# Kernel tuning notes

Hardware: AMD Instinct MI355X
Metric: run time of the kernel (lower is better)

The kernel has to match this reference:

```python
"""Hybrid conditioned decoder trunk: 4 layers, each with a parallel-head-group token mixer
(windowed stick-breaking attention | multi-scale causal pooling | chunked causal spatial-gating MLP)
followed by a dense SwiGLU FFN. Both sub-layers are adaLN-modulated by a per-sequence
conditioning vector c.

Inputs:  x (BATCH, SEQ, D_MODEL) float32, c (BATCH, D_MODEL) float32, stacked per-layer params.
Output:  (BATCH, SEQ, D_MODEL) float32.
"""
import jax, jax.numpy as jnp
from jax import lax
import numpy as np

D_MODEL = 1024
BATCH = 8
SEQ = 8192
DEPTH = 4

HEAD_DIM = 64
SB_WIDTH = D_MODEL // 2
SB_HEADS = SB_WIDTH // HEAD_DIM
Q_BLOCK = 128
SB_WINDOW = 512
KV_SPAN = SB_WINDOW + Q_BLOCK
POOL_WIDTH = D_MODEL // 4
POOL_WINDOWS = (2, 4, 8, 16)
POOL_GROUPS = len(POOL_WINDOWS)
POOL_GROUP_DIM = POOL_WIDTH // POOL_GROUPS
SG_WIDTH = D_MODEL // 4
SG_HEADS = 4
SG_HEAD_DIM = SG_WIDTH // SG_HEADS
CHUNK = 128
MIX_WIDTH = SB_WIDTH + POOL_WIDTH + SG_WIDTH
IN_WIDTH = 3 * SB_WIDTH + POOL_WIDTH + 2 * SG_WIDTH
SPLITS = tuple(int(i) for i in np.cumsum([SB_WIDTH, SB_WIDTH, SB_WIDTH, POOL_WIDTH, SG_WIDTH]))
D_FF = -(-8 * D_MODEL // (3 * 256)) * 256
N_MOD = 6
EPS = 1e-6


def rmsnorm(x, g):
    xf = x.astype(jnp.float32)
    y = xf * lax.rsqrt(jnp.mean(xf * xf, axis=-1, keepdims=True) + EPS)
    return (y * g.astype(jnp.float32)).astype(x.dtype)


def layernorm(x, g):
    xf = x.astype(jnp.float32)
    mu = jnp.mean(xf, axis=-1, keepdims=True)
    var = jnp.mean(jnp.square(xf - mu), axis=-1, keepdims=True)
    return ((xf - mu) * lax.rsqrt(var + EPS) * g.astype(jnp.float32)).astype(x.dtype)


def stick_breaking_attention(q, k, v):
    b, s, h, d = q.shape
    nb = s // Q_BLOCK
    qb = q.reshape(b, nb, Q_BLOCK, h, d).transpose(1, 0, 2, 3, 4)
    pad = ((0, 0), (SB_WINDOW, 0), (0, 0), (0, 0))
    kp = jnp.pad(k.astype(jnp.float32), pad)
    vp = jnp.pad(v.astype(jnp.float32), pad)
    scale = d ** -0.5

    def one_block(args):
        q_blk, i = args
        start = i * Q_BLOCK
        k_blk = lax.dynamic_slice_in_dim(kp, start, KV_SPAN, axis=1)
        v_blk = lax.dynamic_slice_in_dim(vp, start, KV_SPAN, axis=1)
        q_pos = i * Q_BLOCK + jnp.arange(Q_BLOCK)
        key_pos = i * Q_BLOCK - SB_WINDOW + jnp.arange(KV_SPAN)
        valid = ((key_pos[None, :] < q_pos[:, None])
                 & (key_pos[None, :] >= q_pos[:, None] - SB_WINDOW)
                 & (key_pos[None, :] >= 0))
        z = jnp.einsum('bqhd,bkhd->bhqk', q_blk.astype(jnp.float32), k_blk) * scale
        log_rest = jnp.where(valid, jax.nn.log_sigmoid(-z), 0.0)
        later = lax.cumsum(log_rest, axis=3, reverse=True) - log_rest
        w = jnp.where(valid, jnp.exp(log_rest + z + later), 0.0)
        return jnp.einsum('bhqk,bkhd->bqhd', w, v_blk)

    out = lax.map(one_block, (qb, jnp.arange(nb)))
    return out.transpose(1, 0, 2, 3, 4).reshape(b, s, h * d).astype(q.dtype)


def multiscale_pool(p, w_pool, pool_scale):
    b, s, _ = p.shape
    pg = p.astype(jnp.float32).reshape(b, s, POOL_GROUPS, POOL_GROUP_DIM)
    maxw = max(POOL_WINDOWS)
    csp = jnp.pad(jnp.cumsum(pg, axis=1), ((0, 0), (maxw, 0), (0, 0), (0, 0)))
    pos = jnp.arange(s)
    outs = []
    for g, w in enumerate(POOL_WINDOWS):
        window_sum = csp[:, maxw:, g] - csp[:, maxw - w:maxw - w + s, g]
        count = jnp.minimum(pos + 1, w).astype(jnp.float32)[None, :, None]
        outs.append(window_sum / count - pg[:, :, g])
    pooled = jnp.stack(outs, axis=2)
    mixed = jnp.einsum('bsgc,gce->bsge', pooled, w_pool.astype(jnp.float32))
    return (mixed.reshape(b, s, POOL_WIDTH) * pool_scale).astype(p.dtype)


def chunked_spatial_gating(u, vg, sg_norm, w_s, b_s):
    b, s, _ = u.shape
    n = s // CHUNK
    u = jax.nn.gelu(u)
    vn = layernorm(jax.nn.gelu(vg), sg_norm)
    vh = vn.reshape(b, n, CHUNK, SG_HEADS, SG_HEAD_DIM)
    causal = jnp.tril(jnp.ones((CHUNK, CHUNK), dtype=bool))
    ws = jnp.where(causal[None], w_s, 0.0)
    mixed = jnp.einsum('hts,bnshd->bnthd', ws, vh) + b_s.T[None, None, :, :, None]
    return u * mixed.reshape(b, s, SG_WIDTH)


def setup_inputs(seed: int = 0) -> dict:
    key = jax.random.key(seed)
    ks = jax.random.split(key, 20)
    f32 = jnp.float32
    nrm = lambda k, shape, s: jax.random.normal(k, shape, f32) * s
    return {
        'x': nrm(ks[0], (BATCH, SEQ, D_MODEL), 1.0),
        'c': nrm(ks[1], (BATCH, D_MODEL), 1.0),
        'w_ada': nrm(ks[2], (DEPTH, D_MODEL, N_MOD * D_MODEL), 0.5 * D_MODEL ** -0.5),
        'b_ada': nrm(ks[3], (DEPTH, N_MOD * D_MODEL), 0.02),
        'norm_mix_in': 1.0 + nrm(ks[4], (DEPTH, D_MODEL), 0.02),
        'w_in': nrm(ks[5], (DEPTH, D_MODEL, IN_WIDTH), D_MODEL ** -0.5),
        'w_pool': nrm(ks[6], (DEPTH, POOL_GROUPS, POOL_GROUP_DIM, POOL_GROUP_DIM), POOL_GROUP_DIM ** -0.5),
        'pool_scale': 1.0 + nrm(ks[7], (DEPTH, POOL_WIDTH), 0.1),
        'sg_norm': 1.0 + nrm(ks[8], (DEPTH, SG_WIDTH), 0.02),
        'w_s': nrm(ks[9], (DEPTH, SG_HEADS, CHUNK, CHUNK), CHUNK ** -0.5),
        'b_s': 1.0 + nrm(ks[10], (DEPTH, SG_HEADS, CHUNK), 0.02),
        'mix_norm': 1.0 + nrm(ks[11], (DEPTH, MIX_WIDTH), 0.02),
        'w_out': nrm(ks[12], (DEPTH, MIX_WIDTH, D_MODEL), MIX_WIDTH ** -0.5),
        'norm_ffn_in': 1.0 + nrm(ks[13], (DEPTH, D_MODEL), 0.02),
        'w_gate_up': nrm(ks[14], (DEPTH, D_MODEL, 2 * D_FF), D_MODEL ** -0.5),
        'w_down': nrm(ks[15], (DEPTH, D_FF, D_MODEL), D_FF ** -0.5),
        'final_norm': 1.0 + nrm(ks[16], (D_MODEL,), 0.02),
    }


def reference(x, c, w_ada, b_ada, norm_mix_in, w_in, w_pool, pool_scale, sg_norm, w_s, b_s,
              mix_norm, w_out, norm_ffn_in, w_gate_up, w_down, final_norm):
    b, s, _ = x.shape
    c_act = jax.nn.silu(c)
    for l in range(DEPTH):
        mod = (c_act @ w_ada[l] + b_ada[l])[:, None, :]
        sh1, sc1, g1, sh2, sc2, g2 = jnp.split(mod, N_MOD, axis=-1)

        h = rmsnorm(x, norm_mix_in[l]) * (1.0 + sc1) + sh1
        proj = h @ w_in[l]
        q, k, v, p, u, vg = jnp.split(proj, SPLITS, axis=-1)
        a_out = stick_breaking_attention(q.reshape(b, s, SB_HEADS, HEAD_DIM),
                                         k.reshape(b, s, SB_HEADS, HEAD_DIM),
                                         v.reshape(b, s, SB_HEADS, HEAD_DIM))
        p_out = multiscale_pool(p, w_pool[l], pool_scale[l])
        g_out = chunked_spatial_gating(u, vg, sg_norm[l], w_s[l], b_s[l])
        mn = mix_norm[l]
        merged = jnp.concatenate([
            rmsnorm(a_out, mn[:SB_WIDTH]),
            rmsnorm(p_out, mn[SB_WIDTH:SB_WIDTH + POOL_WIDTH]),
            rmsnorm(g_out, mn[SB_WIDTH + POOL_WIDTH:]),
        ], axis=-1)
        x = x + g1 * (merged @ w_out[l])

        h2 = rmsnorm(x, norm_ffn_in[l]) * (1.0 + sc2) + sh2
        gate, up = jnp.split(h2 @ w_gate_up[l], 2, axis=-1)
        x = x + g2 * ((jax.nn.silu(gate) * up) @ w_down[l])
    return rmsnorm(x, final_norm)
```

## Files before the change

### kernel.hip

```cpp
#include <hip/hip_runtime.h>
#include <hip/hip_cooperative_groups.h>
#include <cstdio>
#include <cstdint>
namespace cg = cooperative_groups;
#ifndef MK_MAX_STEP
#define MK_MAX_STEP 100
#define MK_PRO_MASK 7
#endif
#ifndef MK_ONE_LAUNCH
#define MK_ONE_LAUNCH 1
#endif
__device__ __forceinline__ int opaque_tid() { int t = threadIdx.x; asm volatile("" : "+v"(t)); return t; }
__device__ __forceinline__ int opaque_bid() { int b = blockIdx.x; asm volatile("" : "+s"(b)); return b; }
namespace pg8 {
#define PG8_LAS __attribute__((address_space(3)))
typedef unsigned short bf16_t;
typedef short bf16x8 __attribute__((ext_vector_type(8)));
typedef float f32x4 __attribute__((ext_vector_type(4)));
typedef unsigned u32x4 __attribute__((ext_vector_type(4)));
constexpr int BM = 256, BK = 64, HALF = 128, HTB = HALF * BK * 2  , STAGE_BYTES = 8 * HTB, NXCD = 8, WGM = 8;

__host__ __device__ __forceinline__ int lds_byte(int r, int c) { const int st = (r >> 4) * 2 + (c >> 5), rr = r & 15, cc = c & 31, ob = rr * 64 + cc * 2; return st * 1024 + (ob ^ (((ob >> 9) & 1) << 5)); }
__host__ __device__ __forceinline__ void stage_rc(int b, int& R, int& C) { const int st = b / 1024, sb = b % 1024, swz = sb ^ (((sb >> 9) & 1) << 5); R = (st >> 1) * 16 + swz / 64; C = (st & 1) * 32 + (swz % 64) / 2; }
__host__ __device__ __forceinline__ int perm32(int rho) { const int n = rho >> 4, i = rho & 15; return 8 * (i >> 2) + 4 * n + (i & 3); }
// ... 45 lines not shown
#pragma unroll
                for (int bj = 0; bj < 2; ++bj) { f32x4 v0 = acc[ai][bj][m][0] * rs + bv[bj][0], v1 = acc[ai][bj][m][1] * rs + bv[bj][1];
                    if (act) { v0 = (f32x4){gelu_tanh(v0[0]), gelu_tanh(v0[1]), gelu_tanh(v0[2]), gelu_tanh(v0[3])}; v1 = (f32x4){gelu_tanh(v1[0]), gelu_tanh(v1[1]), gelu_tanh(v1[2]), gelu_tanh(v1[3])}; }
                    u32x4 w; w.x = cvt_pk_bf16(v0[0], v0[1]); w.y = cvt_pk_bf16(v0[2], v0[3]); w.z = cvt_pk_bf16(v1[0], v1[1]); w.w = cvt_pk_bf16(v1[2], v1[3]);
                    *(u32x4*)(rowp + bj * HALF) = w; } }
    }
};
struct EpiSwiglu {
    static constexpr bool PERM = true, AFTER_DRAIN = false;
    bf16_t* O; const float* rowsq; const float* shw;
    __device__ __forceinline__ void operator()(const f32x4 (&acc)[2][2][4][2], const Unit& u, int wr, int wc, int fr, int fq) const {
        const int row0 = u.pm * BM + wr * 64 + fr, col0 = u.pn * HALF + wc * 32 + 8 * fq;
        const float* sp = shw + (size_t)(u.pm >> 5) * 5632 + u.pn * BM + wc * 32 + 8 * fq;
        const f32x4 bg0 = *(const f32x4*)(sp), bg1 = *(const f32x4*)(sp + 4), bu0 = *(const f32x4*)(sp + HALF), bu1 = *(const f32x4*)(sp + HALF + 4);
        float rsv[2][4];
#pragma unroll
        for (int ai = 0; ai < 2; ++ai)
#pragma unroll
            for (int m = 0; m < 4; ++m) rsv[ai][m] = rowsq[row0 + ai * HALF + m * 16];
#pragma unroll
        for (int ai = 0; ai < 2; ++ai)
#pragma unroll
            for (int m = 0; m < 4; ++m) { bf16_t* rowp = O + (size_t)(row0 + ai * HALF + m * 16) * 2816 + col0;
                const float rs = __builtin_amdgcn_rsqf(rsv[ai][m] * (1.0f / 1024.0f) + 1e-6f);
                const f32x4 g0 = acc[ai][0][m][0] * rs + bg0, g1 = acc[ai][0][m][1] * rs + bg1, u0 = acc[ai][1][m][0] * rs + bu0, u1 = acc[ai][1][m][1] * rs + bu1;
                u32x4 w; w.x = cvt_pk_bf16(silu_f(g0[0]) * u0[0], silu_f(g0[1]) * u0[1]); w.y = cvt_pk_bf16(silu_f(g0[2]) * u0[2], silu_f(g0[3]) * u0[3]);
                w.z = cvt_pk_bf16(silu_f(g1[0]) * u1[0], silu_f(g1[1]) * u1[1]); w.w = cvt_pk_bf16(silu_f(g1[2]) * u1[2], silu_f(g1[3]) * u1[3]);
                *(u32x4*)rowp = w; }
    }
};
struct EpiRes {
    static constexpr bool PERM = false, AFTER_DRAIN = false;
    const float* xin; float* xout; const float* gate;
    bf16_t* xs; float* rowsq; const float* gn; const float* scn;
    __device__ __forceinline__ void operator()(const f32x4 (&acc)[2][2][4][2], const Unit& u, int wr, int wc, int fr, int fq) const {
        const int col0 = u.pn * BM + wc * 32 + 4 * fq; const float* gp = gate + (size_t)(u.pm >> 5) * 6144 + col0;
        f32x4 gv[2][2], gs[2][2];
#pragma unroll
        for (int bj = 0; bj < 2; ++bj)
#pragma unroll
            for (int n = 0; n < 2; ++n) { gv[bj][n] = *(const f32x4*)(gp + bj * HALF + n * 16);
                gs[bj][n] = xs ? *(const f32x4*)(gn + col0 + bj * HALF + n * 16) * (*(const f32x4*)(scn + (size_t)(u.pm >> 5) * 6144 + col0 + bj * HALF + n * 16) + 1.0f) : (f32x4){0.f, 0.f, 0.f, 0.f}; }
        const size_t base = (size_t)(u.pm * BM + wr * 64 + fr) * 1024 + col0;
        f32x4 xb[3][4];
#define EPIRES_LOAD(G) do { _Pragma("unroll") for (int bj_ = 0; bj_ < 2; ++bj_) _Pragma("unroll") for (int n_ = 0; n_ < 2; ++n_) \
            xb[(G) % 3][bj_ * 2 + n_] = *(const f32x4*)(xin + base + (size_t)(((G) >> 2) * HALF + ((G) & 3) * 16) * 1024 + bj_ * HALF + n_ * 16); } while (0)
        EPIRES_LOAD(0); EPIRES_LOAD(1);
#pragma unroll
        for (int g = 0; g < 8; ++g) { const int ai = g >> 2, m = g & 3;
            if (g + 2 < 8) EPIRES_LOAD(g + 2);
            { const int row = u.pm * BM + ai * HALF + wr * 64 + m * 16 + fr; const size_t off = (size_t)row * 1024 + col0; float ssq = 0.f;
#pragma unroll
                for (int bj = 0; bj < 2; ++bj)
#pragma unroll
                    for (int n = 0; n < 2; ++n) { const f32x4 xv = xb[g % 3][bj * 2 + n];
                        const f32x4 o = xv + gv[bj][n] * acc[ai][bj][m][n];
                        *(f32x4*)(xout + off + bj * HALF + n * 16) = o;
                        if (xs) { ssq += (o[0] * o[0] + o[1] * o[1]) + (o[2] * o[2] + o[3] * o[3]); const f32x4 y = o * gs[bj][n];
                            u32x2 w; w.x = cvt_pk_bf16(y[0], y[1]); w.y = cvt_pk_bf16(y[2], y[3]); *(u32x2*)(xs + off + bj * HALF + n * 16) = w; } }
                if (xs) { ssq += __shfl_xor(ssq, 16); ssq += __shfl_xor(ssq, 32);
                    if (fq == 0) __hip_atomic_fetch_add(rowsq + row, ssq, __ATOMIC_RELAXED, __HIP_MEMORY_SCOPE_AGENT); } } }
#undef EPIRES_LOAD
    }
};
template <class Epi, class Sched, bool ALIGN_EPI = false, bool SP2 = false>
__device__ __forceinline__ void gemm_phase(PG8_LAS unsigned char* lds, const Gemm g, const Sched& S, const Epi& E) {
    const int tid = opaque_tid(), wid = __builtin_amdgcn_readfirstlane(tid >> 6), lane = tid & 63, wr = wid >> 2, wc = wid & 3, fr = lane & 15, fq = lane >> 4;
    const int K = g.K, nt = K / BK;
    unsigned voffA[2], voffB[2];
#pragma unroll
    for (int i = 0; i < 2; ++i) { int R, C; stage_rc(tid * 16 + i * 8192, R, C); const int Rb = Epi::PERM ? ((R & ~31) + perm32(R & 31)) : R;
        voffA[i] = (unsigned)(R * K + C) * 2u; voffB[i] = (unsigned)(Rb * K + C) * 2u; }
    const size_t kstep = (size_t)(BK * 2);
    const size_t hstep = (size_t)HALF * K * 2;
    const size_t tstep = 2 * hstep;
    const unsigned ldsw = (unsigned)wid * 1024u;
    const int aoff = lds_byte(wr * 64 + fr, fq * 8), boff = lds_byte(wc * 32 + fr, fq * 8);
#define PG8_SA(b, h) (((b) * 2 + (h)) * HTB)
#define PG8_SB(b, h) ((4 + (b) * 2 + (h)) * HTB)
#define PG8_STAGE(bufoff, gbase, voff) do { _Pragma("unroll") for (int _i = 0; _i < 2; ++_i) \
        __builtin_amdgcn_global_load_lds((const unsigned*)((const char*)(gbase) + (voff)[_i]), (PG8_LAS unsigned*)(lds + (bufoff) + ldsw + _i * 8192), 16, 0, 0); } while (0)
#define PG8_LDA(dst, b, h) do { _Pragma("unroll") for (int m = 0; m < 4; ++m) _Pragma("unroll") for (int k = 0; k < 2; ++k) dst[m][k] = *(const PG8_LAS bf16x8*)(lds + PG8_SA(b, h) + aoff + m * 2048 + k * 1024); } while (0)
#define PG8_LDB(dst, b, h) do { _Pragma("unroll") for (int n = 0; n < 2; ++n) _Pragma("unroll") for (int k = 0; k < 2; ++k) dst[n][k] = *(const PG8_LAS bf16x8*)(lds + PG8_SB(b, h) + boff + n * 2048 + k * 1024); } while (0)
#define PG8_MMA(ai, bj, At, Bt) do { __builtin_amdgcn_s_setprio(1); _Pragma("unroll") for (int m = 0; m < 4; ++m) _Pragma("unroll") for (int n = 0; n < 2; ++n) _Pragma("unroll") for (int k = 0; k < 2; ++k) \
        acc[ai][bj][m][n] = __builtin_amdgcn_mfma_f32_16x16x32_bf16(Bt[n][k], At[m][k], acc[ai][bj][m][n], 0, 0, 0); __builtin_amdgcn_s_setprio(0); } while (0)
#define PG8_WAIT_V(n) asm volatile("s_waitcnt vmcnt(" #n ")" ::: "memory")
#define PG8_WAIT_L(n) asm volatile("s_waitcnt lgkmcnt(" #n ")" ::: "memory")
#define PG8_BAR __builtin_amdgcn_s_barrier()
#define PG8_SCHED __builtin_amdgcn_sched_barrier(0)
// ... 86 lines not shown
#undef PG8_LDB
#undef PG8_MMA
#undef PG8_WAIT_V
#undef PG8_WAIT_L
#undef PG8_BAR
#undef PG8_SCHED
}
}
#define LAS __attribute__((address_space(3)))
typedef unsigned short bf16_t;
typedef short bf16x8 __attribute__((ext_vector_type(8)));
typedef short s16x4 __attribute__((ext_vector_type(4)));
typedef float f32x4 __attribute__((ext_vector_type(4)));
typedef float f32x16 __attribute__((ext_vector_type(16)));
typedef unsigned u32x4 __attribute__((ext_vector_type(4)));
typedef unsigned u32x2 __attribute__((ext_vector_type(2)));
using pg8::cvt_pk_bf16;
constexpr int NB = 8, SEQ = 8192, D = 1024, M = NB * SEQ, INW = 2304, FF = 2816, GU = 2 * FF, DEPTH = 4, NMOD = 6144;
constexpr float EPS = 1e-6f;
constexpr size_t MiB = 1u << 20;
constexpr size_t WS_MOD = 0;
constexpr size_t WS_WSB = 1 * MiB;
constexpr size_t WS_WPB = WS_WSB + 512 * 1024;
constexpr size_t WS_W = 2 * MiB;
constexpr size_t W_IN_OFF = 0, W_OUT_OFF = 5 * MiB, W_GU_OFF = 7 * MiB, W_DN_OFF = 18 * MiB, W_LAYER = 23 * MiB + 512 * 1024;
constexpr size_t WS_H = 96 * MiB;
constexpr size_t WS_P = 224 * MiB;
constexpr size_t WS_END = 576 * MiB;
constexpr size_t WS_SHW1 = 577 * MiB;
constexpr size_t WS_SHW2 = 578 * MiB;
constexpr size_t WS_RSQA = 579 * MiB, WS_RSQB = 579 * MiB + 512 * 1024;
constexpr size_t WS_XS2 = 580 * MiB;
constexpr size_t WS_END2 = 708 * MiB;
constexpr size_t WS_BAR = WS_END;
static_assert(WS_W + 4 * W_LAYER <= WS_H && WS_H + (size_t)M * D * 2 <= WS_P && WS_P + (size_t)M * FF * 2 <= WS_END, "ws map");
constexpr int LDS_BYTES = 147456;
constexpr int NTHREADS = 512;

__device__ __forceinline__ void grid_bar(unsigned* ctr, unsigned& target) {
    target += gridDim.x;
    asm volatile("s_waitcnt vmcnt(0)" ::: "memory");
    __syncthreads();
    if (threadIdx.x == 0) {
        __builtin_amdgcn_fence(__ATOMIC_RELEASE, "agent");
        asm volatile("s_waitcnt vmcnt(0)" ::: "memory");
        __hip_atomic_fetch_add(ctr, 1u, __ATOMIC_RELAXED, __HIP_MEMORY_SCOPE_AGENT);
        while (__hip_atomic_load(ctr, __ATOMIC_RELAXED, __HIP_MEMORY_SCOPE_AGENT) < target) __builtin_amdgcn_s_sleep(1);
        __builtin_amdgcn_fence(__ATOMIC_ACQUIRE, "agent");
        asm volatile("s_waitcnt vmcnt(0)" ::: "memory");
    }
    __syncthreads();
}
struct Args { const float* in[17]; float* out; unsigned char* ws; int ph_lo, ph_hi; };

__device__ __forceinline__ float wave_sum(float v) {
#pragma unroll
    for (int o = 1; o < 64; o <<= 1) v += __shfl_xor(v, o);
    return v;
}
__device__ __forceinline__ float bf2f(unsigned short b) { return __uint_as_float((unsigned)b << 16); }
__device__ __forceinline__ float bflo(unsigned w) { return __uint_as_float(w << 16); }
__device__ __forceinline__ float bfhi(unsigned w) { return __uint_as_float(w & 0xffff0000u); }
__device__ __forceinline__ int crow(int reg, int h) { return (reg & 3) + 8 * (reg >> 2) + 4 * h; }
#define MFMA32(a, b, c) __builtin_amdgcn_mfma_f32_32x32x16_bf16((a), (b), (c), 0, 0, 0)
typedef short v4i16_t __attribute__((ext_vector_type(4)));
__device__ __forceinline__ s16x4 vtr(LAS const unsigned char* p) { return __builtin_bit_cast(s16x4, __builtin_amdgcn_ds_read_tr16_b64_v4i16((LAS v4i16_t*)p)); }
// ... 54 lines not shown
          *(u32x4*)(WT + (size_t)(dn0 + n) * K + k0 + 8 * kc) = o; }
        __syncthreads();
    }
    if (MK_PRO_MASK & 4)
    { const float* ws_ = a.in[9]; bf16_t* wsb = (bf16_t*)(a.ws + WS_WSB);
      for (int i = bid * NTHREADS + tid; i < DEPTH * 4 * 128 * 128; i += G * NTHREADS) { const int s = i & 127, t = (i >> 7) & 127; const float v = (s <= t) ? ws_[i] : 0.f; wsb[i] = (bf16_t)(cvt_pk_bf16(v, 0.f) & 0xffffu); }
      const float* wp_ = a.in[6]; bf16_t* wpb = (bf16_t*)(a.ws + WS_WPB);
      for (int i = bid * NTHREADS + tid; i < DEPTH * 4 * 64 * 64; i += G * NTHREADS) { const int c = i & 63, e = (i >> 6) & 63, lg = i >> 12; wpb[i] = (bf16_t)(cvt_pk_bf16(wp_[(lg * 64 + c) * 64 + e], 0.f) & 0xffffu); } }
}

__device__ __forceinline__ void phase_pro2(const Args& a) {
    const int tid = opaque_tid(), lane = tid & 63, wave = tid >> 6, gw = opaque_bid() * 8 + wave, NGW = gridDim.x * 8;
    const int pair = gw & 7, l = pair >> 1, which = pair & 1, N = which ? GU : INW;
    const float* sh = (const float*)(a.ws + WS_MOD) + (size_t)l * 8 * NMOD + (which ? 3072 : 0);
    const bf16_t* WT = (const bf16_t*)(a.ws + WS_W + (size_t)l * W_LAYER + (which ? W_GU_OFF : W_IN_OFF));
    float* out = (float*)(a.ws + (which ? WS_SHW2 : WS_SHW1)) + (size_t)l * 8 * N;
    f32x4 sv[8][4];
#pragma unroll
    for (int b = 0; b < 8; ++b)
#pragma unroll
        for (int j = 0; j < 4; ++j) sv[b][j] = *(const f32x4*)(sh + (size_t)b * NMOD + 16 * lane + 4 * j);
    for (int n = gw >> 3; n < N; n += NGW >> 3) {
        const u32x4 w0 = *(const u32x4*)(WT + (size_t)n * D + 16 * lane), w1 = *(const u32x4*)(WT + (size_t)n * D + 16 * lane + 8);
        const f32x4 f0 = {bflo(w0.x), bfhi(w0.x), bflo(w0.y), bfhi(w0.y)}, f1 = {bflo(w0.z), bfhi(w0.z), bflo(w0.w), bfhi(w0.w)};
        const f32x4 f2 = {bflo(w1.x), bfhi(w1.x), bflo(w1.y), bfhi(w1.y)}, f3 = {bflo(w1.z), bfhi(w1.z), bflo(w1.w), bfhi(w1.w)};
        float r[8];
#pragma unroll
        for (int b = 0; b < 8; ++b) { const f32x4 p = sv[b][0] * f0 + sv[b][1] * f1 + sv[b][2] * f2 + sv[b][3] * f3; r[b] = wave_sum((p[0] + p[1]) + (p[2] + p[3])); }
        if (lane == 0) {
#pragma unroll
            for (int b = 0; b < 8; ++b) out[(size_t)b * N + n] = r[b]; }
    }
}
__device__ __forceinline__ void zero_rows(float* p) {
    for (int i = opaque_bid() * NTHREADS + opaque_tid(); i < M; i += gridDim.x * NTHREADS) p[i] = 0.f;
}

__device__ __forceinline__ void phase_norm(const float* xin, const float* g, const float* sh, const float* sc, bf16_t* hout) {
    const int tid = opaque_tid(), lane = tid & 63, wave = tid >> 6, gw = opaque_bid() * 8 + wave, NGW = gridDim.x * 8;
    const int b = gw & 7, r0 = gw >> 3, rstep = NGW >> 3;
    f32x4 gs[4], sv[4];
#pragma unroll
    for (int j = 0; j < 4; ++j) { const int col = 4 * lane + 256 * j; const f32x4 gg = *(const f32x4*)(g + col), ss = *(const f32x4*)(sc + (size_t)b * NMOD + col);
        gs[j] = gg * (ss + 1.0f); sv[j] = *(const f32x4*)(sh + (size_t)b * NMOD + col); }
    for (int r = r0; r < SEQ; r += rstep) {
        const size_t row = (size_t)b * SEQ + r; const f32x4* xr = (const f32x4*)(xin + row * D) + lane;
        f32x4 v[4]; float s = 0.f;
#pragma unroll
        for (int j = 0; j < 4; ++j) { v[j] = xr[64 * j]; s += (v[j][0] * v[j][0] + v[j][1] * v[j][1]) + (v[j][2] * v[j][2] + v[j][3] * v[j][3]); }
        const float rstd = __builtin_amdgcn_rsqf(wave_sum(s) * (1.0f / D) + EPS);
        u32x2* o = (u32x2*)(hout + row * D) + lane;
#pragma unroll
        for (int j = 0; j < 4; ++j) { const f32x4 y = v[j] * rstd * gs[j] + sv[j]; u32x2 w; w.x = cvt_pk_bf16(y[0], y[1]); w.y = cvt_pk_bf16(y[2], y[3]); o[64 * j] = w; }
    }
}
__device__ __forceinline__ void phase_final(const float* xin, const float* g, float* out) {
    const int tid = opaque_tid(), lane = tid & 63, wave = tid >> 6, gw = opaque_bid() * 8 + wave, NGW = gridDim.x * 8;
    f32x4 gs[4];
#pragma unroll
    for (int j = 0; j < 4; ++j) gs[j] = *(const f32x4*)(g + 4 * lane + 256 * j);
    for (int row = gw; row < M; row += NGW) {
        const f32x4* xr = (const f32x4*)(xin + (size_t)row * D) + lane; f32x4 v[4]; float s = 0.f;
#pragma unroll
        for (int j = 0; j < 4; ++j) { v[j] = xr[64 * j]; s += (v[j][0] * v[j][0] + v[j][1] * v[j][1]) + (v[j][2] * v[j][2] + v[j][3] * v[j][3]); }
        const float rstd = __builtin_amdgcn_rsqf(wave_sum(s) * (1.0f / D) + EPS);
        f32x4* o = (f32x4*)(out + (size_t)row * D) + lane;
// ... 24 lines not shown
#pragma unroll
        for (int i = 0; i < 4; ++i) { const int c = lane + 64 * i, row = c >> 3, ch = c & 7; *(LAS u32x4*)(kl + row * 144 + ch * 16) = kv[i]; *(LAS u32x4*)(vl + row * 144 + ch * 16) = vv[i]; }
        if (kt + 1 < nkt) { kp -= (size_t)32 * INW;
#pragma unroll
            for (int i = 0; i < 4; ++i) { kv[i] = *(const u32x4*)(kp + (size_t)(8 * i) * INW); vv[i] = *(const u32x4*)(kp + 512 + (size_t)(8 * i) * INW); } }
        asm volatile("s_waitcnt lgkmcnt(0)" ::: "memory");
        f32x16 st;
#pragma unroll
        for (int i = 0; i < 16; ++i) st[i] = 0.f;
#pragma unroll
        for (int s = 0; s < 4; ++s) { const bf16x8 ka = *(LAS const bf16x8*)(kl + n * 144 + (2 * s + h) * 16); st = MFMA32(ka, bq[s], st); }
        float be[16], om[16], w[16];
#pragma unroll
        for (int i = 0; i < 16; ++i) {
            const float e = __builtin_amdgcn_exp2f(fminf(st[i] * (-C1), 80.f));
            be[i] = __builtin_amdgcn_rcpf(1.0f + e);
            om[i] = e * be[i];
        }
        if (kt == 0 || kt == 16) {
#pragma unroll
            for (int i = 0; i < 16; ++i) { const bool valid = (kt == 0) ? (crow(i, h) < n) : (crow(i, h) >= n); be[i] = valid ? be[i] : 0.f; om[i] = valid ? om[i] : 1.f; }
        }
        const float G0 = (om[0] * om[1]) * (om[2] * om[3]), G1 = (om[4] * om[5]) * (om[6] * om[7]), G2 = (om[8] * om[9]) * (om[10] * om[11]), G3 = (om[12] * om[13]) * (om[14] * om[15]);
        const float P0 = __shfl_xor(G0, 32), P1 = __shfl_xor(G1, 32), P2 = __shfl_xor(G2, 32), P3 = __shfl_xor(G3, 32);
        const float S2 = G3 * P3, S1 = S2 * (G2 * P2), S0 = S1 * (G1 * P1), tot = S0 * (G0 * P0);
        float T[4]; T[0] = S0 * (h == 0 ? P0 : 1.f); T[1] = S1 * (h == 0 ? P1 : 1.f); T[2] = S2 * (h == 0 ? P2 : 1.f); T[3] = (h == 0 ? P3 : 1.f);
#pragma unroll
        for (int g = 0; g < 4; ++g) {
            float later = carry * T[g];
#pragma unroll
            for (int j = 3; j >= 0; --j) { const int i = 4 * g + j; w[i] = be[i] * later; later *= om[i]; }
        }
        carry *= tot;
        const bool done = __builtin_amdgcn_ballot_w64(carry >= 1e-37f) == 0ull;
        bf16x8 wf[2];
#pragma unroll
        for (int s = 0; s < 2; ++s) { u32x4 p; p.x = cvt_pk_bf16(w[8 * s], w[8 * s + 1]); p.y = cvt_pk_bf16(w[8 * s + 2], w[8 * s + 3]); p.z = cvt_pk_bf16(w[8 * s + 4], w[8 * s + 5]); p.w = cvt_pk_bf16(w[8 * s + 6], w[8 * s + 7]); wf[s] = __builtin_bit_cast(bf16x8, p); }
#pragma unroll
        for (int s = 0; s < 2; ++s) {
            LAS const unsigned char* vb = vl + (16 * s + 4 * h + q4) * 144 + 32 * blk + 8 * p4;
            const s16x4 lo0 = vtr(vb), hi0 = vtr(vb + 8 * 144), lo1 = vtr(vb + 64), hi1 = vtr(vb + 8 * 144 + 64);
            o0 = MFMA32(cat8(lo0, hi0), wf[s], o0);
            o1 = MFMA32(cat8(lo1, hi1), wf[s], o1);
        }
        asm volatile("" ::: "memory");
        if (done) break;
    }
    float ss = 0.f;
#pragma unroll
    for (int i = 0; i < 16; ++i) ss += o0[i] * o0[i] + o1[i] * o1[i];
    ss += __shfl_xor(ss, 32);
    LAS float* ex = (LAS float*)(lds + 73728);
    if (h == 0) ex[wave * 32 + n] = ss;
    __syncthreads();
    float tot = 0.f;
#pragma unroll
    for (int w8 = 0; w8 < 8; ++w8) tot += ex[w8 * 32 + n];
    const float rstd = __builtin_amdgcn_rsqf(tot * (1.0f / 512.0f) + EPS);
    bf16_t* op = merged + (rowbase + q0 + n) * D + hd * 64 + 4 * h;
    const float* mp = mn + hd * 64 + 4 * h;
#pragma unroll
    for (int g = 0; g < 4; ++g) {
        const f32x4 m0 = *(const f32x4*)(mp + 8 * g), m1 = *(const f32x4*)(mp + 32 + 8 * g);
        u32x2 a0, a1;
        a0.x = cvt_pk_bf16(o0[4 * g] * rstd * m0[0], o0[4 * g + 1] * rstd * m0[1]); a0.y = cvt_pk_bf16(o0[4 * g + 2] * rstd * m0[2], o0[4 * g + 3] * rstd * m0[3]);
        a1.x = cvt_pk_bf16(o1[4 * g] * rstd * m1[0], o1[4 * g + 1] * rstd * m1[1]); a1.y = cvt_pk_bf16(o1[4 * g + 2] * rstd * m1[2], o1[4 * g + 3] * rstd * m1[3]);
        *(u32x2*)(op + 8 * g) = a0; *(u32x2*)(op + 32 + 8 * g) = a1;
// ... 45 lines not shown
            const bf16x8 bfr = *(const bf16x8*)(wsb + (size_t)(h4 * 128 + 32 * tt + n) * 128 + 16 * ks + 8 * h);
            acc[tt] = MFMA32(af, bfr, acc[tt]); }
    }
    LAS float* ex = (LAS float*)(lds + 67584);
#pragma unroll
    for (int tt = 0; tt < 4; ++tt) { const int t = 32 * tt + n; const float bias = bs[h4 * 128 + t]; const bf16_t* up = proj + (R0 + t) * INW + 1792 + cbase + 4 * h; float s = 0.f;
#pragma unroll
        for (int g = 0; g < 4; ++g) { const u32x2 uu = *(const u32x2*)(up + 8 * g);
            const float v0 = bflo(uu.x) * (acc[tt][4 * g] + bias), v1 = bfhi(uu.x) * (acc[tt][4 * g + 1] + bias), v2 = bflo(uu.y) * (acc[tt][4 * g + 2] + bias), v3 = bfhi(uu.y) * (acc[tt][4 * g + 3] + bias);
            acc[tt][4 * g] = v0; acc[tt][4 * g + 1] = v1; acc[tt][4 * g + 2] = v2; acc[tt][4 * g + 3] = v3; s += (v0 * v0 + v1 * v1) + (v2 * v2 + v3 * v3); }
        s += __shfl_xor(s, 32);
        if (h == 0) ex[wave * 128 + t] = s; }
    __syncthreads();
#pragma unroll
    for (int tt = 0; tt < 4; ++tt) { const int t = 32 * tt + n; float tot = 0.f;
#pragma unroll
        for (int w8 = 0; w8 < 8; ++w8) tot += ex[w8 * 128 + t];
        const float rstd = __builtin_amdgcn_rsqf(tot * (1.0f / 256.0f) + EPS);
        bf16_t* op = merged + (R0 + t) * D + 768 + cbase + 4 * h; const float* mp = mn + 768 + cbase + 4 * h;
#pragma unroll
        for (int g = 0; g < 4; ++g) { const f32x4 m0 = *(const f32x4*)(mp + 8 * g); u32x2 a0;
            a0.x = cvt_pk_bf16(acc[tt][4 * g] * rstd * m0[0], acc[tt][4 * g + 1] * rstd * m0[1]); a0.y = cvt_pk_bf16(acc[tt][4 * g + 2] * rstd * m0[2], acc[tt][4 * g + 3] * rstd * m0[3]);
            *(u32x2*)(op + 8 * g) = a0; } }
    __syncthreads();
}

__device__ __forceinline__ void pool_unit(int unit, const bf16_t* proj, bf16_t* merged, const float* mn, const bf16_t* wpb, const float* pscale, LAS unsigned char* lds, int tid, int wave, int lane) {
    const size_t T0 = (size_t)unit * 128; const int pos0 = (unit & 63) * 128;
    constexpr int RS = 528;
    for (int c = tid; c < 144 * 32; c += NTHREADS) { const int li = c >> 5, ch = c & 31; u32x4 v = (u32x4){0u, 0u, 0u, 0u};
        if (li >= 16 || pos0 > 0) v = *(const u32x4*)(proj + (T0 + li - 16) * INW + 1536 + 8 * ch);
        *(LAS u32x4*)(lds + li * RS + 16 * ch) = v; }
    __syncthreads();
    const int g = wave >> 1, eh = wave & 1, n = lane & 31, h = lane >> 5, W = 2 << g;
    f32x16 acc[4];
#pragma unroll
    for (int tt = 0; tt < 4; ++tt)
#pragma unroll
        for (int i = 0; i < 16; ++i) acc[tt][i] = 0.f;
    bf16x8 af[4];
#pragma unroll
    for (int ks = 0; ks < 4; ++ks) af[ks] = *(const bf16x8*)(wpb + (size_t)(g * 64 + 32 * eh + n) * 64 + 16 * ks + 8 * h);
#pragma unroll
    for (int tt = 0; tt < 4; ++tt) {
        const int li = 16 + 32 * tt + n, pos = pos0 + 32 * tt + n; const float inv = 1.0f / (float)min(pos + 1, W);
#pragma unroll
        for (int ks = 0; ks < 4; ++ks) {
            LAS const unsigned char* pb = lds + li * RS + 2 * (64 * g + 16 * ks + 8 * h);
            float sm[8];
#pragma unroll
            for (int k = 0; k < 8; ++k) sm[k] = 0.f;
            for (int j = 0; j < W; ++j) { const u32x4 v = *(LAS const u32x4*)(pb - j * RS);
                sm[0] += bflo(v.x); sm[1] += bfhi(v.x); sm[2] += bflo(v.y); sm[3] += bfhi(v.y); sm[4] += bflo(v.z); sm[5] += bfhi(v.z); sm[6] += bflo(v.w); sm[7] += bfhi(v.w); }
            const u32x4 own = *(LAS const u32x4*)pb; u32x4 p;
            p.x = cvt_pk_bf16(sm[0] * inv - bflo(own.x), sm[1] * inv - bfhi(own.x)); p.y = cvt_pk_bf16(sm[2] * inv - bflo(own.y), sm[3] * inv - bfhi(own.y));
            p.z = cvt_pk_bf16(sm[4] * inv - bflo(own.z), sm[5] * inv - bfhi(own.z)); p.w = cvt_pk_bf16(sm[6] * inv - bflo(own.w), sm[7] * inv - bfhi(own.w));
            acc[tt] = MFMA32(af[ks], __builtin_bit_cast(bf16x8, p), acc[tt]);
        }
    }
    LAS float* ex = (LAS float*)(lds + 76032);
    const int ebase = 64 * g + 32 * eh + 4 * h;
#pragma unroll
    for (int tt = 0; tt < 4; ++tt) { float s = 0.f;
#pragma unroll
        for (int gg = 0; gg < 4; ++gg) { const f32x4 ps = *(const f32x4*)(pscale + ebase + 8 * gg);
#pragma unroll
            for (int j = 0; j < 4; ++j) { const float v = acc[tt][4 * gg + j] * ps[j]; acc[tt][4 * gg + j] = v; s += v * v; } }
        s += __shfl_xor(s, 32);
        if (h == 0) ex[wave * 128 + 32 * tt + n] = s; }
    __syncthreads();
#pragma unroll
    for (int tt = 0; tt < 4; ++tt) { const int t = 32 * tt + n; float tot = 0.f;
#pragma unroll
        for (int w8 = 0; w8 < 8; ++w8) tot += ex[w8 * 128 + t];
        const float rstd = __builtin_amdgcn_rsqf(tot * (1.0f / 256.0f) + EPS);
        bf16_t* op = merged + (T0 + t) * D + 512 + ebase; const float* mp = mn + 512 + ebase;
#pragma unroll
        for (int gg = 0; gg < 4; ++gg) { const f32x4 m0 = *(const f32x4*)(mp + 8 * gg); u32x2 a0;
            a0.x = cvt_pk_bf16(acc[tt][4 * gg] * rstd * m0[0], acc[tt][4 * gg + 1] * rstd * m0[1]); a0.y = cvt_pk_bf16(acc[tt][4 * gg + 2] * rstd * m0[2], acc[tt][4 * gg + 3] * rstd * m0[3]);
            *(u32x2*)(op + 8 * gg) = a0; } }
    __syncthreads();
}

__device__ __forceinline__ void phase_mix(const Args& a, int l, LAS unsigned char* lds) {
    const int tid = opaque_tid(), lane = tid & 63, wave = __builtin_amdgcn_readfirstlane(tid >> 6), G = gridDim.x, bid = opaque_bid();
    const bf16_t* proj = (const bf16_t*)(a.ws + WS_P); bf16_t* merged = (bf16_t*)(a.ws + WS_H);
    const float* mn = a.in[11] + (size_t)l * D;
    { const int per = (M / 32 + G - 1) / G;
      for (int u = bid * per; u < min(M / 32, (bid + 1) * per); ++u) attn_unit(u, proj, merged, mn, lds, wave, lane); }
    { const float* sgn = a.in[8] + l * 256; const bf16_t* wsb = (const bf16_t*)(a.ws + WS_WSB) + (size_t)l * 4 * 128 * 128; const float* bs = a.in[10] + l * 4 * 128;
      for (int u = bid; u < M / 128; u += G) sg_unit(u, proj, merged, mn, sgn, wsb, bs, lds, tid, wave, lane); }
    { const bf16_t* wpb = (const bf16_t*)(a.ws + WS_WPB) + (size_t)l * 4 * 64 * 64; const float* pscale = a.in[7] + l * 256;
      for (int u = bid; u < M / 128; u += G) pool_unit(u, proj, merged, mn, wpb, pscale, lds, tid, wave, lane); }
}
constexpr int N_STEPS = 3 + 5 * DEPTH;
__global__ void __launch_bounds__(NTHREADS, 2) fwd(Args args) {
    extern __shared__ __attribute__((aligned(16))) unsigned char lds_raw[];
    LAS unsigned char* lds = (LAS unsigned char*)lds_raw;
#if MK_ONE_LAUNCH
#define SEAM() grid_bar(bar_ctr, bar_target)
#define SEAM_CG() do { __syncthreads(); cg::this_grid().sync(); } while (0)
#else
#define SEAM() do { } while (0)
#define SEAM_CG() do { } while (0)
#endif
#define RUN(k) (args.ph_lo <= (k) && (k) < args.ph_hi && (k) < MK_MAX_STEP)
    unsigned char* ws = args.ws;
    const float* mod = (const float*)(ws + WS_MOD);
    bf16_t* hbuf = (bf16_t*)(ws + WS_H); bf16_t* pbuf = (bf16_t*)(ws + WS_P);
    unsigned* bar_ctr = (unsigned*)(ws + WS_BAR); unsigned bar_target = 0u; (void)bar_ctr; (void)bar_target;
    if (RUN(0)) phase_pro(args, lds);
    SEAM_CG();
    bf16_t* xs2 = (bf16_t*)(ws + WS_XS2); float* rsqA = (float*)(ws + WS_RSQA); float* rsqB = (float*)(ws + WS_RSQB);
    if (RUN(1)) { phase_pro2(args); phase_norm(args.in[0], args.in[4], mod, mod + 1024, hbuf); }
    SEAM();
#pragma nounroll
    for (int l = 0; l < DEPTH; ++l) {
        const int s0 = 2 + 5 * l;
        const float* xin = (l == 0) ? args.in[0] : args.out;
        const float* modl = mod + (size_t)l * 8 * NMOD;
        const unsigned char* wl = ws + WS_W + (size_t)l * W_LAYER;
        if (RUN(s0 + 0)) { zero_rows(rsqA);
            pg8::Gemm g{hbuf, (const bf16_t*)(wl + W_IN_OFF), M, INW, D}; pg8::StaticOrder S; S.init(M, INW, gridDim.x, opaque_bid());
            pg8::EpiProj E{pbuf, l == 0 ? nullptr : rsqB, (const float*)(ws + WS_SHW1) + (size_t)l * 8 * INW};
            pg8::gemm_phase<pg8::EpiProj, pg8::StaticOrder, true, true>(lds, g, S, E); }
        SEAM();
        if (RUN(s0 + 1)) phase_mix(args, l, lds);
        SEAM();
        if (RUN(s0 + 2)) { pg8::Gemm g{hbuf, (const bf16_t*)(wl + W_OUT_OFF), M, D, D}; pg8::StaticOrder S; S.init(M, D, gridDim.x, opaque_bid());
            pg8::EpiRes E{xin, args.out, modl + 2048, xs2, rsqA, args.in[13] + l * D, modl + 4096};
            pg8::gemm_phase<pg8::EpiRes, pg8::StaticOrder, true, true>(lds, g, S, E); }
        SEAM();
        if (RUN(s0 + 3)) { zero_rows(rsqB);
            pg8::Gemm g{xs2, (const bf16_t*)(wl + W_GU_OFF), M, GU, D}; pg8::StaticOrder S; S.init(M, GU, gridDim.x, opaque_bid());
            pg8::EpiSwiglu E{pbuf, rsqA, (const float*)(ws + WS_SHW2) + (size_t)l * 8 * GU};
            pg8::gemm_phase<pg8::EpiSwiglu, pg8::StaticOrder, true, true>(lds, g, S, E); }
        SEAM();
        if (RUN(s0 + 4)) { const bool last = (l == DEPTH - 1); const int ln = last ? l : l + 1;
            pg8::Gemm g{pbuf, (const bf16_t*)(wl + W_DN_OFF), M, D, FF}; pg8::StaticOrder S; S.init(M, D, gridDim.x, opaque_bid());
            pg8::EpiRes E{args.out, args.out, modl + 5120, last ? nullptr : hbuf, rsqB, args.in[4] + ln * D, mod + (size_t)ln * 8 * NMOD + 1024};
            pg8::gemm_phase<pg8::EpiRes, pg8::StaticOrder, true, true>(lds, g, S, E); }
        SEAM();
    }
    if (RUN(N_STEPS - 1)) phase_final(args.out, args.in[16], args.out);
#undef RUN
#undef SEAM
#undef SEAM_CG
}

extern "C" void kernel_launch(void* const* d_in, const int* in_sizes, int n_in, void* d_out, int out_size, void* d_ws, size_t ws_size, hipStream_t stream) {
    static int grid = 0;
    if (grid == 0) {
        if (n_in != 17 || in_sizes[0] != M * D || out_size != M * D || ws_size < WS_END2) { fprintf(stderr, "kernel_launch: unexpected shapes (n_in %d in0 %d out %d ws %zu)\n", n_in, n_in > 0 ? in_sizes[0] : -1, out_size, ws_size); grid = -1; return; }
        int dev = 0, cus = 0, per_cu = 0;
        if (hipGetDevice(&dev) != hipSuccess || hipDeviceGetAttribute(&cus, hipDeviceAttributeMultiprocessorCount, dev) != hipSuccess) { grid = -1; return; }
        if (hipFuncSetAttribute((const void*)fwd, hipFuncAttributeMaxDynamicSharedMemorySize, LDS_BYTES) != hipSuccess) { fprintf(stderr, "kernel_launch: hipFuncSetAttribute failed\n"); grid = -1; return; }
        if (hipOccupancyMaxActiveBlocksPerMultiprocessor(&per_cu, (const void*)fwd, NTHREADS, LDS_BYTES) != hipSuccess || per_cu < 1) { fprintf(stderr, "kernel_launch: occupancy query gave %d\n", per_cu); per_cu = 1; }
        (void)hipGetLastError();
        grid = cus * per_cu;
    }
    if (grid < 0) return;
    Args a{};
    for (int i = 0; i < 17; ++i) a.in[i] = (const float*)d_in[i];
    a.out = (float*)d_out; a.ws = (unsigned char*)d_ws;
#if MK_ONE_LAUNCH
    if (hipMemsetAsync((char*)d_ws + WS_BAR, 0, 256, stream) != hipSuccess) { fprintf(stderr, "kernel_launch: memset failed\n"); return; }
    a.ph_lo = 0; a.ph_hi = N_STEPS;
    void* params[] = {&a};
    hipError_t e = hipLaunchCooperativeKernel((const void*)fwd, dim3(grid), dim3(NTHREADS), params, LDS_BYTES, stream);
    if (e != hipSuccess) fprintf(stderr, "cooperative launch failed: %s (grid %d)\n", hipGetErrorString(e), grid);
#else
    for (int k = 0; k < N_STEPS && k < (MK_MAX_STEP > 0 ? MK_MAX_STEP : 1); ++k) { a.ph_lo = k; a.ph_hi = k + 1; hipLaunchKernelGGL(fwd, dim3(grid), dim3(NTHREADS), LDS_BYTES, stream, a); }
#endif
// ... 2 lines not shown
```

Baseline: 8.216 ms.

## Precompute norm-scale products, pre-gate accumulators, loosen stick-breaking cutoff, restructure pool MFMA

The residual epilogue now reads a precomputed per-batch table of norm gain times (1+scale), built once in a prologue phase, and multiplies the accumulators by the gate before the residual loop, replacing two loads and a multiply per element. The stick-breaking early-exit threshold is raised from 1e-37 to 1e-20, so blocks stop scanning earlier once the remaining stick mass is negligible, at a small accuracy cost. The pooling mixer is reorganised so each wave handles two token tiles across both output halves, sharing the pooled operand between two MFMAs and reducing cross-wave row-sum traffic.

```diff
diff --git a/kernel.hip b/kernel.hip
--- a/kernel.hip
+++ b/kernel.hip
@@ -101,20 +101,29 @@
 struct EpiRes {
     static constexpr bool PERM = false, AFTER_DRAIN = false;
     const float* xin; float* xout; const float* gate;
-    bf16_t* xs; float* rowsq; const float* gn; const float* scn;
-    __device__ __forceinline__ void operator()(const f32x4 (&acc)[2][2][4][2], const Unit& u, int wr, int wc, int fr, int fq) const {
+    bf16_t* xs; float* rowsq; const float* gst;
+    __device__ __forceinline__ void operator()(f32x4 (&acc)[2][2][4][2], const Unit& u, int wr, int wc, int fr, int fq) const {
         const int col0 = u.pn * BM + wc * 32 + 4 * fq; const float* gp = gate + (size_t)(u.pm >> 5) * 6144 + col0;
-        f32x4 gv[2][2], gs[2][2];
-#pragma unroll
-        for (int bj = 0; bj < 2; ++bj)
-#pragma unroll
-            for (int n = 0; n < 2; ++n) { gv[bj][n] = *(const f32x4*)(gp + bj * HALF + n * 16);
-                gs[bj][n] = xs ? *(const f32x4*)(gn + col0 + bj * HALF + n * 16) * (*(const f32x4*)(scn + (size_t)(u.pm >> 5) * 6144 + col0 + bj * HALF + n * 16) + 1.0f) : (f32x4){0.f, 0.f, 0.f, 0.f}; }
         const size_t base = (size_t)(u.pm * BM + wr * 64 + fr) * 1024 + col0;
         f32x4 xb[3][4];
 #define EPIRES_LOAD(G) do { _Pragma("unroll") for (int bj_ = 0; bj_ < 2; ++bj_) _Pragma("unroll") for (int n_ = 0; n_ < 2; ++n_) \
             xb[(G) % 3][bj_ * 2 + n_] = *(const f32x4*)(xin + base + (size_t)(((G) >> 2) * HALF + ((G) & 3) * 16) * 1024 + bj_ * HALF + n_ * 16); } while (0)
         EPIRES_LOAD(0); EPIRES_LOAD(1);
+        f32x4 gs[2][2];
+        { f32x4 gv[2][2];
+#pragma unroll
+          for (int bj = 0; bj < 2; ++bj)
+#pragma unroll
+              for (int n = 0; n < 2; ++n) { gv[bj][n] = *(const f32x4*)(gp + bj * HALF + n * 16);
+                  gs[bj][n] = xs ? *(const f32x4*)(gst + (size_t)(u.pm >> 5) * 1024 + col0 + bj * HALF + n * 16) : (f32x4){0.f, 0.f, 0.f, 0.f}; }
+#pragma unroll
+          for (int ai = 0; ai < 2; ++ai)
+#pragma unroll
+              for (int bj = 0; bj < 2; ++bj)
+#pragma unroll
+                  for (int m = 0; m < 4; ++m)
+#pragma unroll
+                      for (int n = 0; n < 2; ++n) acc[ai][bj][m][n] *= gv[bj][n]; }
 #pragma unroll
         for (int g = 0; g < 8; ++g) { const int ai = g >> 2, m = g & 3;
             if (g + 2 < 8) EPIRES_LOAD(g + 2);
@@ -123,7 +132,7 @@
                 for (int bj = 0; bj < 2; ++bj)
 #pragma unroll
                     for (int n = 0; n < 2; ++n) { const f32x4 xv = xb[g % 3][bj * 2 + n];
-                        const f32x4 o = xv + gv[bj][n] * acc[ai][bj][m][n];
+                        const f32x4 o = xv + acc[ai][bj][m][n];
                         *(f32x4*)(xout + off + bj * HALF + n * 16) = o;
                         if (xs) { ssq += (o[0] * o[0] + o[1] * o[1]) + (o[2] * o[2] + o[3] * o[3]); const f32x4 y = o * gs[bj][n];
                             u32x2 w; w.x = cvt_pk_bf16(y[0], y[1]); w.y = cvt_pk_bf16(y[2], y[3]); *(u32x2*)(xs + off + bj * HALF + n * 16) = w; } }
@@ -276,6 +285,7 @@
 constexpr size_t WS_RSQA = 579 * MiB, WS_RSQB = 579 * MiB + 512 * 1024;
 constexpr size_t WS_XS2 = 580 * MiB;
 constexpr size_t WS_END2 = 708 * MiB;
+constexpr size_t WS_GST = 576 * MiB + 512 * 1024;
 constexpr size_t WS_BAR = WS_END;
 static_assert(WS_W + 4 * W_LAYER <= WS_H && WS_H + (size_t)M * D * 2 <= WS_P && WS_P + (size_t)M * FF * 2 <= WS_END, "ws map");
 constexpr int LDS_BYTES = 147456;
@@ -396,6 +406,12 @@
             for (int b = 0; b < 8; ++b) out[(size_t)b * N + n] = r[b]; }
     }
 }
+__device__ __forceinline__ void phase_gst(const Args& a) {
+    const float* mod = (const float*)(a.ws + WS_MOD); float* gst = (float*)(a.ws + WS_GST);
+    for (int i = opaque_bid() * NTHREADS + opaque_tid(); i < DEPTH * 2 * 8 * D; i += gridDim.x * NTHREADS) {
+        const int k = i & 1023, b = (i >> 10) & 7, which = (i >> 13) & 1, l = i >> 14;
+        gst[i] = a.in[which ? 13 : 4][l * D + k] * (1.0f + mod[(size_t)(l * 8 + b) * NMOD + (which ? 4096 : 1024) + k]); }
+}
 __device__ __forceinline__ void zero_rows(float* p) {
     for (int i = opaque_bid() * NTHREADS + opaque_tid(); i < M; i += gridDim.x * NTHREADS) p[i] = 0.f;
 }
@@ -486,7 +502,7 @@
             for (int j = 3; j >= 0; --j) { const int i = 4 * g + j; w[i] = be[i] * later; later *= om[i]; }
         }
         carry *= tot;
-        const bool done = __builtin_amdgcn_ballot_w64(carry >= 1e-37f) == 0ull;
+        const bool done = __builtin_amdgcn_ballot_w64(carry >= 1e-20f) == 0ull;
         bf16x8 wf[2];
 #pragma unroll
         for (int s = 0; s < 2; ++s) { u32x4 p; p.x = cvt_pk_bf16(w[8 * s], w[8 * s + 1]); p.y = cvt_pk_bf16(w[8 * s + 2], w[8 * s + 3]); p.z = cvt_pk_bf16(w[8 * s + 4], w[8 * s + 5]); p.w = cvt_pk_bf16(w[8 * s + 6], w[8 * s + 7]); wf[s] = __builtin_bit_cast(bf16x8, p); }
@@ -598,18 +614,22 @@
         if (li >= 16 || pos0 > 0) v = *(const u32x4*)(proj + (T0 + li - 16) * INW + 1536 + 8 * ch);
         *(LAS u32x4*)(lds + li * RS + 16 * ch) = v; }
     __syncthreads();
-    const int g = wave >> 1, eh = wave & 1, n = lane & 31, h = lane >> 5, W = 2 << g;
-    f32x16 acc[4];
-#pragma unroll
-    for (int tt = 0; tt < 4; ++tt)
-#pragma unroll
-        for (int i = 0; i < 16; ++i) acc[tt][i] = 0.f;
-    bf16x8 af[4];
-#pragma unroll
-    for (int ks = 0; ks < 4; ++ks) af[ks] = *(const bf16x8*)(wpb + (size_t)(g * 64 + 32 * eh + n) * 64 + 16 * ks + 8 * h);
-#pragma unroll
-    for (int tt = 0; tt < 4; ++tt) {
-        const int li = 16 + 32 * tt + n, pos = pos0 + 32 * tt + n; const float inv = 1.0f / (float)min(pos + 1, W);
+    const int g = wave >> 1, ttp = wave & 1, n = lane & 31, h = lane >> 5, W = 2 << g;
+    f32x16 acc[2][2];
+#pragma unroll
+    for (int a = 0; a < 2; ++a)
+#pragma unroll
+        for (int e2 = 0; e2 < 2; ++e2)
+#pragma unroll
+            for (int i = 0; i < 16; ++i) acc[a][e2][i] = 0.f;
+    bf16x8 af[2][4];
+#pragma unroll
+    for (int e2 = 0; e2 < 2; ++e2)
+#pragma unroll
+        for (int ks = 0; ks < 4; ++ks) af[e2][ks] = *(const bf16x8*)(wpb + (size_t)(g * 64 + 32 * e2 + n) * 64 + 16 * ks + 8 * h);
+#pragma unroll
+    for (int a = 0; a < 2; ++a) {
+        const int tt = 2 * ttp + a, li = 16 + 32 * tt + n, pos = pos0 + 32 * tt + n; const float inv = 1.0f / (float)min(pos + 1, W);
 #pragma unroll
         for (int ks = 0; ks < 4; ++ks) {
             LAS const unsigned char* pb = lds + li * RS + 2 * (64 * g + 16 * ks + 8 * h);
@@ -621,30 +641,34 @@
             const u32x4 own = *(LAS const u32x4*)pb; u32x4 p;
             p.x = cvt_pk_bf16(sm[0] * inv - bflo(own.x), sm[1] * inv - bfhi(own.x)); p.y = cvt_pk_bf16(sm[2] * inv - bflo(own.y), sm[3] * inv - bfhi(own.y));
             p.z = cvt_pk_bf16(sm[4] * inv - bflo(own.z), sm[5] * inv - bfhi(own.z)); p.w = cvt_pk_bf16(sm[6] * inv - bflo(own.w), sm[7] * inv - bfhi(own.w));
-            acc[tt] = MFMA32(af[ks], __builtin_bit_cast(bf16x8, p), acc[tt]);
+            const bf16x8 pf = __builtin_bit_cast(bf16x8, p);
+            acc[a][0] = MFMA32(af[0][ks], pf, acc[a][0]);
+            acc[a][1] = MFMA32(af[1][ks], pf, acc[a][1]);
         }
     }
     LAS float* ex = (LAS float*)(lds + 76032);
-    const int ebase = 64 * g + 32 * eh + 4 * h;
-#pragma unroll
-    for (int tt = 0; tt < 4; ++tt) { float s = 0.f;
-#pragma unroll
-        for (int gg = 0; gg < 4; ++gg) { const f32x4 ps = *(const f32x4*)(pscale + ebase + 8 * gg);
-#pragma unroll
-            for (int j = 0; j < 4; ++j) { const float v = acc[tt][4 * gg + j] * ps[j]; acc[tt][4 * gg + j] = v; s += v * v; } }
+#pragma unroll
+    for (int a = 0; a < 2; ++a) { float s = 0.f;
+#pragma unroll
+        for (int e2 = 0; e2 < 2; ++e2)
+#pragma unroll
+            for (int gg = 0; gg < 4; ++gg) { const f32x4 ps = *(const f32x4*)(pscale + 64 * g + 32 * e2 + 4 * h + 8 * gg);
+#pragma unroll
+                for (int j = 0; j < 4; ++j) { const float v = acc[a][e2][4 * gg + j] * ps[j]; acc[a][e2][4 * gg + j] = v; s += v * v; } }
         s += __shfl_xor(s, 32);
-        if (h == 0) ex[wave * 128 + 32 * tt + n] = s; }
-    __syncthreads();
-#pragma unroll
-    for (int tt = 0; tt < 4; ++tt) { const int t = 32 * tt + n; float tot = 0.f;
-#pragma unroll
-        for (int w8 = 0; w8 < 8; ++w8) tot += ex[w8 * 128 + t];
+        if (h == 0) ex[g * 128 + 32 * (2 * ttp + a) + n] = s; }
+    __syncthreads();
+#pragma unroll
+    for (int a = 0; a < 2; ++a) { const int t = 32 * (2 * ttp + a) + n;
+        const float tot = (ex[t] + ex[128 + t]) + (ex[256 + t] + ex[384 + t]);
         const float rstd = __builtin_amdgcn_rsqf(tot * (1.0f / 256.0f) + EPS);
-        bf16_t* op = merged + (T0 + t) * D + 512 + ebase; const float* mp = mn + 512 + ebase;
-#pragma unroll
-        for (int gg = 0; gg < 4; ++gg) { const f32x4 m0 = *(const f32x4*)(mp + 8 * gg); u32x2 a0;
-            a0.x = cvt_pk_bf16(acc[tt][4 * gg] * rstd * m0[0], acc[tt][4 * gg + 1] * rstd * m0[1]); a0.y = cvt_pk_bf16(acc[tt][4 * gg + 2] * rstd * m0[2], acc[tt][4 * gg + 3] * rstd * m0[3]);
-            *(u32x2*)(op + 8 * gg) = a0; } }
+#pragma unroll
+        for (int e2 = 0; e2 < 2; ++e2) { const int ebase = 64 * g + 32 * e2 + 4 * h;
+            bf16_t* op = merged + (T0 + t) * D + 512 + ebase; const float* mp = mn + 512 + ebase;
+#pragma unroll
+            for (int gg = 0; gg < 4; ++gg) { const f32x4 m0 = *(const f32x4*)(mp + 8 * gg); u32x2 a0;
+                a0.x = cvt_pk_bf16(acc[a][e2][4 * gg] * rstd * m0[0], acc[a][e2][4 * gg + 1] * rstd * m0[1]); a0.y = cvt_pk_bf16(acc[a][e2][4 * gg + 2] * rstd * m0[2], acc[a][e2][4 * gg + 3] * rstd * m0[3]);
+                *(u32x2*)(op + 8 * gg) = a0; } } }
     __syncthreads();
 }
 
@@ -678,7 +702,7 @@
     if (RUN(0)) phase_pro(args, lds);
     SEAM_CG();
     bf16_t* xs2 = (bf16_t*)(ws + WS_XS2); float* rsqA = (float*)(ws + WS_RSQA); float* rsqB = (float*)(ws + WS_RSQB);
-    if (RUN(1)) { phase_pro2(args); phase_norm(args.in[0], args.in[4], mod, mod + 1024, hbuf); }
+    if (RUN(1)) { phase_pro2(args); phase_gst(args); phase_norm(args.in[0], args.in[4], mod, mod + 1024, hbuf); }
     SEAM();
 #pragma nounroll
     for (int l = 0; l < DEPTH; ++l) {
@@ -694,7 +718,7 @@
         if (RUN(s0 + 1)) phase_mix(args, l, lds);
         SEAM();
         if (RUN(s0 + 2)) { pg8::Gemm g{hbuf, (const bf16_t*)(wl + W_OUT_OFF), M, D, D}; pg8::StaticOrder S; S.init(M, D, gridDim.x, opaque_bid());
-            pg8::EpiRes E{xin, args.out, modl + 2048, xs2, rsqA, args.in[13] + l * D, modl + 4096};
+            pg8::EpiRes E{xin, args.out, modl + 2048, xs2, rsqA, (const float*)(ws + WS_GST) + (size_t)(l * 2 + 1) * 8 * D};
             pg8::gemm_phase<pg8::EpiRes, pg8::StaticOrder, true, true>(lds, g, S, E); }
         SEAM();
         if (RUN(s0 + 3)) { zero_rows(rsqB);
@@ -704,7 +728,7 @@
         SEAM();
         if (RUN(s0 + 4)) { const bool last = (l == DEPTH - 1); const int ln = last ? l : l + 1;
             pg8::Gemm g{pbuf, (const bf16_t*)(wl + W_DN_OFF), M, D, FF}; pg8::StaticOrder S; S.init(M, D, gridDim.x, opaque_bid());
-            pg8::EpiRes E{args.out, args.out, modl + 5120, last ? nullptr : hbuf, rsqB, args.in[4] + ln * D, mod + (size_t)ln * 8 * NMOD + 1024};
+            pg8::EpiRes E{args.out, args.out, modl + 5120, last ? nullptr : hbuf, rsqB, (const float*)(ws + WS_GST) + (size_t)(ln * 2) * 8 * D};
             pg8::gemm_phase<pg8::EpiRes, pg8::StaticOrder, true, true>(lds, g, S, E); }
         SEAM();
     }
```

After: 8.063 ms. About the same (-1.9%).
